# Kernel optimization log

Measured on AMD Instinct MI355X. Metric: run time of the kernel, lower is better.

Reference implementation:

```python
"""One inference step of a 2-layer YOCO-style hybrid decoder: layer 0 is a Hawk/Griffin RG-LRU recurrent block,
layer 1 is a stick-breaking attention block that reads one K/V computed once from the residual stream after
the last RG-LRU layer. Every layer is a single gated mixer sub-layer with sandwich RMSNorm:
    x <- x + RMSNorm_post(mixer(RMSNorm_pre(x)))

Inputs:
  x_prompt   (BATCH, SEQ, D_MODEL)           new sequences, positions 0..SEQ-1
  x_sample   (DEC_BATCH, DEC_SEQ, D_MODEL)   new tokens at positions PAST_LEN..PAST_LEN+DEC_SEQ-1
  cache_k    (N_PHYS_PAGES, PAGE_SIZE, KV_HEADS, HEAD_DIM)  paged shared K pool
  cache_v    (N_PHYS_PAGES, PAGE_SIZE, KV_HEADS, HEAD_DIM)  paged shared V pool
  state_conv (DEC_BATCH, N_A_LAYERS, CONV_W-1, D_RNN)       last conv input rows per RG-LRU layer
  state_h    (DEC_BATCH, N_A_LAYERS, D_RNN)                 RG-LRU hidden state per RG-LRU layer
  page_table (DEC_BATCH, N_PAGES) int32, N_PAGES = PAST_LEN // PAGE_SIZE
  weights (see setup_inputs)

Output tuple:
  (y_prompt        (BATCH, SEQ, D_MODEL),
   y_sample        (DEC_BATCH, DEC_SEQ, D_MODEL),
   state_conv_prompt (BATCH, N_A_LAYERS, CONV_W-1, D_RNN),
   state_h_prompt    (BATCH, N_A_LAYERS, D_RNN),
   cache_k_prompt    (BATCH, SEQ, KV_HEADS, HEAD_DIM),
   cache_v_prompt    (BATCH, SEQ, KV_HEADS, HEAD_DIM),
   state_conv_sample (DEC_BATCH, N_A_LAYERS, CONV_W-1, D_RNN),
   state_h_sample    (DEC_BATCH, N_A_LAYERS, D_RNN),
   cache_k_sample    (DEC_BATCH, DEC_SEQ, KV_HEADS, HEAD_DIM),
   cache_v_sample    (DEC_BATCH, DEC_SEQ, KV_HEADS, HEAD_DIM))
"""
import math
import jax, jax.numpy as jnp
from jax import lax

D_MODEL = 2048
BATCH = 2
SEQ = 4096
DEPTH = 2
DEC_BATCH = 32
DEC_SEQ = 4
PAST_LEN = 8192
PAGE_SIZE = 128

N_A_LAYERS = DEPTH // 2
N_B_LAYERS = DEPTH - N_A_LAYERS
D_RNN = (D_MODEL * 5) // 4
LRU_BLOCK = 256
N_LRU_BLOCKS = D_RNN // LRU_BLOCK
CONV_W = 4
LRU_C = 8.0
HEAD_DIM = 128
N_HEADS = D_MODEL // HEAD_DIM
KV_HEADS = 4
GROUP = N_HEADS // KV_HEADS
ATT_WIDTH = N_HEADS * HEAD_DIM
KV_WIDTH = KV_HEADS * HEAD_DIM
Q_BLOCK = 128
LOGIT_BIAS_INIT = -8.0
EPS = 1e-6


def rms_norm(x, g):
    xf = x.astype(jnp.float32)
    y = xf * lax.rsqrt(jnp.mean(xf * xf, axis=-1, keepdims=True) + EPS)
    return (y * g.astype(jnp.float32)).astype(x.dtype)


def rglru_mixer(u, conv_buf, h0, w_in, conv_w, conv_b, w_r, b_r, w_i, b_i, lam, w_out):
    """u (B,T,D); conv_buf (B,CONV_W-1,D_RNN); h0 (B,D_RNN). Returns out (B,T,D), new buf, final h."""
    B, T, _ = u.shape
    proj = u @ w_in
    xr, gate = proj[..., :D_RNN], proj[..., D_RNN:]
    xpad = jnp.concatenate([conv_buf.astype(xr.dtype), xr], axis=1)
    xc = conv_b + xpad[:, 0:T] * conv_w[0]
    for k in range(1, CONV_W):
        xc = xc + xpad[:, k:k + T] * conv_w[k]
    new_buf = xpad[:, T:]
    xb = xc.reshape(B, T, N_LRU_BLOCKS, LRU_BLOCK)
    r = jax.nn.sigmoid(jnp.einsum('btnc,ncd->btnd', xb, w_r).reshape(B, T, D_RNN) + b_r)
    i = jax.nn.sigmoid(jnp.einsum('btnc,ncd->btnd', xb, w_i).reshape(B, T, D_RNN) + b_i)
    log_a = -LRU_C * r.astype(jnp.float32) * jax.nn.softplus(-lam.astype(jnp.float32))
    a = jnp.exp(log_a)
    b = jnp.sqrt(-jnp.expm1(2.0 * log_a)) * (i * xc).astype(jnp.float32)

    def step(h, ab):
        a_t, b_t = ab
        h = a_t * h + b_t
        return h, h

    h_last, hs = lax.scan(step, h0.astype(jnp.float32),
                          (jnp.swapaxes(a, 0, 1), jnp.swapaxes(b, 0, 1)))
    y = jnp.swapaxes(hs, 0, 1).astype(u.dtype) * jax.nn.silu(gate)
    return y @ w_out, new_buf, h_last


def stick_breaking_block(qb, qpos, k, v, kpos, bias):
    """qb (B,QB,KV,G,dh); qpos (QB,); k,v (B,S,KV,dh); kpos (S,); bias (KV,G). Strictly causal stick-breaking."""
    z = jnp.einsum('bqkgd,bskd->bkgqs', qb, k).astype(jnp.float32) / math.sqrt(HEAD_DIM)
    z = z + bias.astype(jnp.float32)[None, :, :, None, None]
    mask = kpos[None, :] < qpos[:, None]
    log_keep = jnp.where(mask, jax.nn.log_sigmoid(-z), 0.0)
    suffix = lax.cumsum(log_keep, axis=4, reverse=True) - log_keep
    attn = jnp.where(mask, jnp.exp(jax.nn.log_sigmoid(z) + suffix), 0.0)
    o = jnp.einsum('bkgqs,bskd->bqkgd', attn.astype(v.dtype), v)
    return o.reshape(qb.shape[0], qb.shape[1], ATT_WIDTH)


def stick_breaking_mixer(u, k, v, q_pos, k_pos, w_in, bias, w_out):
    """u (B,T,D); shared k,v (B,S,KV,dh). Query-side projection, logit bias and SiLU gate are per layer."""
    B, T, _ = u.shape
    proj = u @ w_in
    q, gate = proj[..., :ATT_WIDTH], proj[..., ATT_WIDTH:]
    qb_len = min(Q_BLOCK, T)
    n_blk = T // qb_len
    qs = q.reshape(B, n_blk, qb_len, KV_HEADS, GROUP, HEAD_DIM).transpose(1, 0, 2, 3, 4, 5)
    ps = q_pos.reshape(n_blk, qb_len)
    bias_g = bias.reshape(KV_HEADS, GROUP)
    o = lax.map(lambda a: stick_breaking_block(a[0], a[1], k, v, k_pos, bias_g), (qs, ps))
    o = jnp.swapaxes(o, 0, 1).reshape(B, T, ATT_WIDTH)
    return (o * jax.nn.silu(gate)) @ w_out


def run_group(x, conv_state, h_state, past_k, past_v, g_pre, g_post, a_w_in, a_conv_w, a_conv_b,
              a_w_r, a_b_r, a_w_i, a_b_i, a_lambda, a_w_out, kv_norm, w_k, w_v, b_w_in, b_logit, b_w_out):
    B, T, _ = x.shape
    P = past_k.shape[1]
    q_pos = P + jnp.arange(T, dtype=jnp.int32)
    k_pos = jnp.arange(P + T, dtype=jnp.int32)
    new_bufs, new_hs = [], []
    k_new = v_new = k_all = v_all = None
    for layer in range(DEPTH):
        u = rms_norm(x, g_pre[layer])
        if layer < N_A_LAYERS:
            out, buf, hl = rglru_mixer(u, conv_state[:, layer], h_state[:, layer], a_w_in[layer],
                                       a_conv_w[layer], a_conv_b[layer], a_w_r[layer], a_b_r[layer],
                                       a_w_i[layer], a_b_i[layer], a_lambda[layer], a_w_out[layer])
            new_bufs.append(buf)
            new_hs.append(hl)
        else:
            j = layer - N_A_LAYERS
            out = stick_breaking_mixer(u, k_all, v_all, q_pos, k_pos, b_w_in[j], b_logit[j], b_w_out[j])
        x = x + rms_norm(out, g_post[layer])
        if layer == N_A_LAYERS - 1:
            s = rms_norm(x, kv_norm)
            k_new = (s @ w_k).reshape(B, T, KV_HEADS, HEAD_DIM)
            v_new = (s @ w_v).reshape(B, T, KV_HEADS, HEAD_DIM)
            k_all = jnp.concatenate([past_k.astype(k_new.dtype), k_new], axis=1)
            v_all = jnp.concatenate([past_v.astype(v_new.dtype), v_new], axis=1)
    return x, jnp.stack(new_bufs, axis=1), jnp.stack(new_hs, axis=1), k_new, v_new


def setup_inputs(seed: int = 0) -> dict:
    key = jax.random.key(seed)
    ks = jax.random.split(key, 24)
    f32 = jnp.float32
    n_pages = PAST_LEN // PAGE_SIZE
    n_used = DEC_BATCH * n_pages
    n_phys = n_used + max(1, n_used // 4)
    nrm = lambda k, shape, s: jax.random.normal(k, shape, f32) * s
    x_prompt = nrm(ks[0], (BATCH, SEQ, D_MODEL), 1.0)
    x_sample = nrm(ks[1], (DEC_BATCH, DEC_SEQ, D_MODEL), 1.0)
    cache_k = nrm(ks[2], (n_phys, PAGE_SIZE, KV_HEADS, HEAD_DIM), 1.0)
    cache_v = nrm(ks[3], (n_phys, PAGE_SIZE, KV_HEADS, HEAD_DIM), 1.0)
    state_conv = nrm(ks[4], (DEC_BATCH, N_A_LAYERS, CONV_W - 1, D_RNN), 1.0)
    state_h = nrm(ks[5], (DEC_BATCH, N_A_LAYERS, D_RNN), 0.5)
    page_table = jax.random.permutation(ks[6], n_phys)[:n_used].astype(jnp.int32).reshape(DEC_BATCH, n_pages)
    g_pre = 1.0 + nrm(ks[7], (DEPTH, D_MODEL), 0.05)
    g_post = 1.0 + nrm(ks[8], (DEPTH, D_MODEL), 0.05)
    a_w_in = nrm(ks[9], (N_A_LAYERS, D_MODEL, 2 * D_RNN), D_MODEL ** -0.5)
    a_conv_w = nrm(ks[10], (N_A_LAYERS, CONV_W, D_RNN), CONV_W ** -0.5)
    a_conv_b = nrm(ks[11], (N_A_LAYERS, D_RNN), 0.01)
    a_w_r = nrm(ks[12], (N_A_LAYERS, N_LRU_BLOCKS, LRU_BLOCK, LRU_BLOCK), LRU_BLOCK ** -0.5)
    a_b_r = nrm(ks[13], (N_A_LAYERS, D_RNN), 0.01)
    a_w_i = nrm(ks[14], (N_A_LAYERS, N_LRU_BLOCKS, LRU_BLOCK, LRU_BLOCK), LRU_BLOCK ** -0.5)
    a_b_i = nrm(ks[15], (N_A_LAYERS, D_RNN), 0.01)
    a_c = jax.random.uniform(ks[16], (N_A_LAYERS, D_RNN), f32, minval=0.9, maxval=0.999)
    a_base = a_c ** (1.0 / LRU_C)
    a_lambda = jnp.log(a_base) - jnp.log1p(-a_base)
    a_w_out = nrm(ks[17], (N_A_LAYERS, D_RNN, D_MODEL), D_RNN ** -0.5)
    kv_norm = 1.0 + nrm(ks[18], (D_MODEL,), 0.05)
    w_k = nrm(ks[19], (D_MODEL, KV_WIDTH), D_MODEL ** -0.5)
    w_v = nrm(ks[20], (D_MODEL, KV_WIDTH), D_MODEL ** -0.5)
    b_w_in = nrm(ks[21], (N_B_LAYERS, D_MODEL, 2 * ATT_WIDTH), D_MODEL ** -0.5)
    b_logit = LOGIT_BIAS_INIT + nrm(ks[23], (N_B_LAYERS, N_HEADS), 0.1)
    b_w_out = nrm(ks[22], (N_B_LAYERS, ATT_WIDTH, D_MODEL), ATT_WIDTH ** -0.5)
    return {"x_prompt": x_prompt, "x_sample": x_sample, "cache_k": cache_k, "cache_v": cache_v,
            "state_conv": state_conv, "state_h": state_h, "page_table": page_table,
            "g_pre": g_pre, "g_post": g_post, "a_w_in": a_w_in, "a_conv_w": a_conv_w,
            "a_conv_b": a_conv_b, "a_w_r": a_w_r, "a_b_r": a_b_r, "a_w_i": a_w_i, "a_b_i": a_b_i,
            "a_lambda": a_lambda, "a_w_out": a_w_out, "kv_norm": kv_norm, "w_k": w_k, "w_v": w_v,
            "b_w_in": b_w_in, "b_logit": b_logit, "b_w_out": b_w_out}


def reference(x_prompt, x_sample, cache_k, cache_v, state_conv, state_h, page_table, g_pre, g_post,
              a_w_in, a_conv_w, a_conv_b, a_w_r, a_b_r, a_w_i, a_b_i, a_lambda, a_w_out, kv_norm,
              w_k, w_v, b_w_in, b_logit, b_w_out):
    weights = (g_pre, g_post, a_w_in, a_conv_w, a_conv_b, a_w_r, a_b_r, a_w_i, a_b_i, a_lambda,
               a_w_out, kv_norm, w_k, w_v, b_w_in, b_logit, b_w_out)
    Bp = x_prompt.shape[0]
    zero_conv = jnp.zeros((Bp, N_A_LAYERS, CONV_W - 1, D_RNN), x_prompt.dtype)
    zero_h = jnp.zeros((Bp, N_A_LAYERS, D_RNN), jnp.float32)
    empty_kv = jnp.zeros((Bp, 0, KV_HEADS, HEAD_DIM), x_prompt.dtype)
    y_prompt, conv_p, h_p, k_p, v_p = run_group(x_prompt, zero_conv, zero_h, empty_kv, empty_kv, *weights)
    Bs, n_pages = page_table.shape
    past_k = cache_k[page_table].reshape(Bs, n_pages * PAGE_SIZE, KV_HEADS, HEAD_DIM)
    past_v = cache_v[page_table].reshape(Bs, n_pages * PAGE_SIZE, KV_HEADS, HEAD_DIM)
    y_sample, conv_s, h_s, k_s, v_s = run_group(x_sample, state_conv, state_h, past_k, past_v, *weights)
    return (y_prompt, y_sample, conv_p, h_p, k_p, v_p, conv_s, h_s, k_s, v_s)
```

## Files before the change

### kernel.hip

```cpp
#include <hip/hip_runtime.h>
#include <cstdio>
#include <cstdint>

#ifndef MK_N_LAUNCHES
#define MK_N_LAUNCHES 1
#endif

namespace pg8 {
#define PG8_LAS __attribute__((address_space(3)))
typedef unsigned short bf16_t;
typedef short bf16x8 __attribute__((ext_vector_type(8)));
typedef float f32x4 __attribute__((ext_vector_type(4)));
typedef unsigned u32x4 __attribute__((ext_vector_type(4)));
typedef unsigned u32x2 __attribute__((ext_vector_type(2)));
constexpr int BM = 256, BK = 64, HALF = 128, HTB = HALF * BK * 2, STAGE_BYTES = 8 * HTB, NXCD = 8, WGM = 8;

__host__ __device__ __forceinline__ int lds_byte(int r, int c) { const int st = (r >> 4) * 2 + (c >> 5), rr = r & 15, cc = c & 31, ob = rr * 64 + cc * 2; return st * 1024 + (ob ^ (((ob >> 9) & 1) << 5)); }
__host__ __device__ __forceinline__ void stage_rc(int b, int& R, int& C) { const int st = b / 1024, sb = b % 1024, swz = sb ^ (((sb >> 9) & 1) << 5); R = (st >> 1) * 16 + swz / 64; C = (st & 1) * 32 + (swz % 64) / 2; }
__host__ __device__ __forceinline__ int perm32(int rho) { const int n = rho >> 4, i = rho & 15; return 8 * (i >> 2) + 4 * n + (i & 3); }

struct Unit { int pm, pn, nt, aux; const char* a; const char* b; };
struct Gemm { int lda, ldb; };

struct Order {
    int nMp, nN, nP, nS, G, c, ntP, ntS, pmS, ablk;
    const char* A; const char* B; size_t tstepA, tstepB, ksplit;
    bool sfirst = false;
    unsigned* sig = nullptr; int sig_lo = 0, sig_hi = 0;
    unsigned* wait_cnt = nullptr; unsigned wait_n = 0;
    __device__ void init(const bf16_t* A_, const bf16_t* B_, int lda, int ldb, int nMp_, int nN_, int K, int nsplit, int pmS_, int ablk_, int G_, int c_) {
        A = (const char*)A_; B = (const char*)B_; nMp = nMp_; nN = nN_; nP = nMp * nN; nS = nN * nsplit; G = G_; c = c_; ntP = K / BK; ntS = K / nsplit / BK; pmS = pmS_; ablk = ablk_;
        tstepA = (size_t)BM * lda * 2; tstepB = (size_t)BM * ldb * 2; ksplit = (size_t)(K / nsplit) * 2; }
    __device__ bool next(int i, Unit& u) const {
        const long L0 = (long)i * G + c; if (L0 >= nP + nS) return false;
        const long L = sfirst ? (L0 < nS ? nP + L0 : L0 - nS) : L0;
        if (L < nP) {
            int wgid = (int)L; { const int q = nP / NXCD, r = nP % NXCD, xcd = wgid % NXCD, off = wgid / NXCD; wgid = (xcd < r ? xcd * (q + 1) : r * (q + 1) + (xcd - r) * q) + off; }
            const int nig = WGM * nN, gid = wgid / nig, fm = gid * WGM, gsz = (nMp - fm) < WGM ? (nMp - fm) : WGM;
            u.pm = fm + ((wgid % nig) % gsz); u.pn = (wgid % nig) / gsz; u.nt = ntP; u.aux = 0;
            u.a = A + (size_t)u.pm * tstepA + (ablk ? (size_t)(u.pn >> 1) * 512 : (size_t)0); u.b = B + (size_t)u.pn * tstepB;
        } else {
            const int j = (int)L - nP; u.pn = j % nN; u.aux = j / nN; u.pm = pmS; u.nt = ntS;
            u.a = A + (size_t)pmS * tstepA + (size_t)u.aux * ksplit + (ablk ? (size_t)(u.pn >> 1) * 512 : (size_t)0); u.b = B + (size_t)u.pn * tstepB + (size_t)u.aux * ksplit;
        }
        return true;
    }
    __device__ __forceinline__ void a_ready(const Unit& u) const {
        if (wait_cnt && u.pm == pmS) {
            for (unsigned sp = 0; __hip_atomic_load(wait_cnt, __ATOMIC_RELAXED, __HIP_MEMORY_SCOPE_AGENT) < wait_n && sp < (1u << 20); ++sp) __builtin_amdgcn_s_sleep(2);
            __builtin_amdgcn_fence(__ATOMIC_ACQUIRE, "agent");
            asm volatile("s_waitcnt vmcnt(0)" ::: "memory");
        } }
    __device__ __forceinline__ void done(const Unit& u) const {
        if (sig && u.pm == pmS && u.pn >= sig_lo && u.pn < sig_hi) {
            asm volatile("s_waitcnt vmcnt(0)" ::: "memory");
            if ((threadIdx.x & 63) == 0) { __builtin_amdgcn_fence(__ATOMIC_RELEASE, "agent"); asm volatile("s_waitcnt vmcnt(0)" ::: "memory"); (void)__hip_atomic_fetch_add(sig, 1u, __ATOMIC_RELAXED, __HIP_MEMORY_SCOPE_AGENT); } } }
};

__device__ __forceinline__ unsigned cvt_pk_bf16(float lo, float hi) { unsigned r; asm volatile("v_cvt_pk_bf16_f32 %0, %1, %2" : "=v"(r) : "v"(lo), "v"(hi)); return r; }

template <class Epi, class Sched, bool ALIGN_EPI = false, bool SP2 = false>
__device__ __forceinline__ void gemm_phase(PG8_LAS unsigned char* lds, const Gemm g, const Sched& S, const Epi& E) {
    int tid_ = threadIdx.x; asm volatile("" : "+v"(tid_));
    const int tid = tid_, wid = __builtin_amdgcn_readfirstlane(tid >> 6), lane = tid & 63, wr = wid >> 2, wc = wid & 3, fr = lane & 15, fq = lane >> 4;
    unsigned voffA[2], voffB[2];
#pragma unroll
    for (int i = 0; i < 2; ++i) { int R, C; stage_rc(tid * 16 + i * 8192, R, C); const int Rb = Epi::PERM ? ((R & ~31) + perm32(R & 31)) : R;
        const int Ra = Epi::PERMA ? ((R & ~63) + 4 * (R & 15) + ((R >> 4) & 3)) : R;
        voffA[i] = (unsigned)(Ra * g.lda + C) * 2u; voffB[i] = (unsigned)(Rb * g.ldb + C) * 2u; }
    const size_t kstep = (size_t)(BK * 2);
    const size_t hstepA = (size_t)HALF * g.lda * 2, hstepB = (size_t)HALF * g.ldb * 2;
    const unsigned ldsw = (unsigned)wid * 1024u;
    const int aoff = lds_byte(wr * 64 + fr, fq * 8), boff = lds_byte(wc * 32 + fr, fq * 8);
#define PG8_SA(b, h) (((b) * 2 + (h)) * HTB)
#define PG8_SB(b, h) ((4 + (b) * 2 + (h)) * HTB)
#define PG8_STAGE(bufoff, gbase, voff) do { _Pragma("unroll") for (int _i = 0; _i < 2; ++_i) \
        __builtin_amdgcn_global_load_lds((const unsigned*)((const char*)(gbase) + (voff)[_i]), (PG8_LAS unsigned*)(lds + (bufoff) + ldsw + _i * 8192), 16, 0, 0); } while (0)
#define PG8_LDA(dst, b, h) do { _Pragma("unroll") for (int m = 0; m < 4; ++m) _Pragma("unroll") for (int k = 0; k < 2; ++k) dst[m][k] = *(const PG8_LAS bf16x8*)(lds + PG8_SA(b, h) + aoff + m * 2048 + k * 1024); } while (0)
#define PG8_LDB(dst, b, h) do { _Pragma("unroll") for (int n = 0; n < 2; ++n) _Pragma("unroll") for (int k = 0; k < 2; ++k) dst[n][k] = *(const PG8_LAS bf16x8*)(lds + PG8_SB(b, h) + boff + n * 2048 + k * 1024); } while (0)
#define PG8_MMA(ai, bj, At, Bt) do { __builtin_amdgcn_s_setprio(1); _Pragma("unroll") for (int m = 0; m < 4; ++m) _Pragma("unroll") for (int n = 0; n < 2; ++n) _Pragma("unroll") for (int k = 0; k < 2; ++k) \
        acc[ai][bj][m][n] = __builtin_amdgcn_mfma_f32_16x16x32_bf16(Bt[n][k], At[m][k], acc[ai][bj][m][n], 0, 0, 0); __builtin_amdgcn_s_setprio(0); } while (0)
#define PG8_WAIT_V(n) asm volatile("s_waitcnt vmcnt(" #n ")" ::: "memory")
#define PG8_WAIT_L(n) asm volatile("s_waitcnt lgkmcnt(" #n ")" ::: "memory")
#define PG8_BAR __builtin_amdgcn_s_barrier()
#define PG8_SCHED __builtin_amdgcn_sched_barrier(0)
    Unit cur, nxt; int ui = 0;
    if (!S.next(0, cur)) return;
// ... 74 lines not shown
        cur = nxt; cA = nA; cB = nB; ++ui;
        if constexpr (ALIGN_EPI) { if (wr == 1) PG8_BAR; }
    }
    PG8_WAIT_V(0);
    if constexpr (!ALIGN_EPI) { if (wr == 0) PG8_BAR; }
    PG8_BAR;
#undef PG8_SA
#undef PG8_SB
#undef PG8_STAGE
#undef PG8_LDA
#undef PG8_LDB
#undef PG8_MMA
#undef PG8_WAIT_V
#undef PG8_WAIT_L
#undef PG8_BAR
#undef PG8_SCHED
}
}

constexpr int NWAVES = 8;
constexpr int N_LAUNCHES = MK_N_LAUNCHES;
constexpr int NPHASE = 13;
constexpr int DM = 2048, SEQ = 4096, MPROMPT = 8192, MSAMP = 128, MREAL = 8320, MPAD = 8448;
constexpr int DR = 2560;
constexpr int HD = 128, KVW = 512;
constexpr int NPG = 64;
constexpr float EPS = 1e-6f;
constexpr float LOG2E = 1.4426950408889634f;
constexpr float QSCALE = 1.4426950408889634f / 11.313708498984761f;
constexpr float MASKV = -1.0e30f;
constexpr size_t O_YP = 0, O_YS = 16777216, O_CVP = 17039360, O_HP = 17054720, O_KP = 17059840, O_VP = 21254144, O_CVS = 25448448, O_HS = 25694208, O_KS = 25776128, O_VS = 25841664, O_END = 25907200;
constexpr size_t MiB = 1u << 20;
#if defined(PROBE_EXTRA) || MK_N_LAUNCHES != 1
constexpr size_t WS_CTL = 0, CTL_ZERO_BYTES = 1 * MiB;
#else
constexpr size_t WS_CTL = 0, CTL_ZERO_BYTES = (size_t)(4096 + 3456) * 4;
#endif
constexpr size_t WS_W1T = 2 * MiB, WS_WGT = 22 * MiB, WS_W3T = 25 * MiB, WS_W4T = 35 * MiB, WS_W5T = 55 * MiB;
constexpr size_t WS_CL = 63 * MiB, WS_SA = 64 * MiB, WS_SB = 65 * MiB, WS_LT = 66 * MiB, WS_PO = 67 * MiB;
constexpr size_t WS_XN = 84 * MiB, WS_XR = 117 * MiB, WS_GT = 159 * MiB, WS_XC = 201 * MiB, WS_Y = 243 * MiB;
constexpr size_t WS_AL = 285 * MiB, WS_BB = 368 * MiB, WS_OUT = 451 * MiB, WS_X1 = 517 * MiB;
constexpr size_t WS_KB = 583 * MiB, WS_VT = 592 * MiB, WS_QB = 600 * MiB, WS_G2 = 633 * MiB, WS_AO = 666 * MiB, WS_OUTS = 700 * MiB, WS_END = 724 * MiB;
constexpr int CW_BAR = 4096;
constexpr int CW_SIG = 2048;
constexpr int CW_CMB = 1024;
constexpr int RING_OFF = 0, RING_BYTES = 131072;
constexpr int LDSCTL_OFF = RING_BYTES, MISC_OFF = LDSCTL_OFF + 320;
constexpr int LDS_BYTES = 147456;

#define GAS __attribute__((address_space(1)))
#define LAS __attribute__((address_space(3)))
typedef unsigned short bf16;
typedef unsigned v4u __attribute__((ext_vector_type(4)));
typedef unsigned v2u __attribute__((ext_vector_type(2)));
typedef float f32x4 __attribute__((ext_vector_type(4)));
typedef float f32x16 __attribute__((ext_vector_type(16)));
typedef short bf16x8 __attribute__((ext_vector_type(8)));
typedef short s16x4 __attribute__((ext_vector_type(4)));
typedef GAS unsigned gu32;
#define RLX_AGENT __ATOMIC_RELAXED, __HIP_MEMORY_SCOPE_AGENT
#define LDS_WAIT() asm volatile("s_waitcnt lgkmcnt(0)" ::: "memory")
__device__ __forceinline__ unsigned f2bf(float f) { unsigned u = __builtin_bit_cast(unsigned, f); return (u + 0x7fffu + ((u >> 16) & 1u)) >> 16; }
typedef float f32x2_t __attribute__((ext_vector_type(2))); typedef __bf16 bf16x2_t __attribute__((ext_vector_type(2)));
__device__ __forceinline__ unsigned pk2(float lo, float hi) { f32x2_t v = {lo, hi}; bf16x2_t b = __builtin_convertvector(v, bf16x2_t); return __builtin_bit_cast(unsigned, b); }
__device__ __forceinline__ float bf2f(unsigned short b) { return __builtin_bit_cast(float, (unsigned)b << 16); }
__device__ __forceinline__ float bflo(unsigned w) { return __builtin_bit_cast(float, w << 16); }
__device__ __forceinline__ float bfhi(unsigned w) { return __builtin_bit_cast(float, w & 0xffff0000u); }
__device__ __forceinline__ float ex2(float x) { return __builtin_amdgcn_exp2f(x); }
__device__ __forceinline__ float lg2(float x) { return __builtin_amdgcn_logf(x); }
__device__ __forceinline__ float sigmoid_f(float x) { return __builtin_amdgcn_rcpf(1.f + ex2(-LOG2E * x)); }
__device__ __forceinline__ float silu_f(float x) { return x * sigmoid_f(x); }

#define XB_TMO      128
#define XB_XCNT(j)  (256  + 64 * (j))
#define XB_XSUB(j)  (1280 + 64 * (j))
#define XB_XGEN(j)  (2304 + 64 * (j))
// ... 127 lines not shown
        for (int ai = 0; ai < 2; ++ai)
#pragma unroll
            for (int n = 0; n < 2; ++n) {
                const f32x4 br = *(const f32x4*)(b_r + chb + 16 * n), bi = *(const f32x4*)(b_i + chb + 16 * n), c4 = *(const f32x4*)(cl + chb + 16 * n);
                float As[4] = {1.f, 1.f, 1.f, 1.f}, Bs[4] = {0.f, 0.f, 0.f, 0.f};
#pragma unroll
                for (int m = 0; m < 4; ++m) { const size_t ro = (size_t)(trow + ai * 128 + m) * DR + chb + 16 * n;
                    const v2u xw = *(const v2u*)(XC + ro);
                    const float xc[4] = {bflo(xw.x), bfhi(xw.x), bflo(xw.y), bfhi(xw.y)};
                    const f32x4 ar = acc[ai][0][m][n] + br, ig = acc[ai][1][m][n] + bi;
                    v4u w;
#pragma unroll
                    for (int j = 0; j < 4; ++j) { const float r = sigmoid_f(ar[j]), ii = sigmoid_f(ig[j]); const float la = r * c4[j], a = ex2(la); const float om = __builtin_fmaf(-a, a, 1.0f);
                        const float bb = __builtin_amdgcn_sqrtf(__builtin_fmaxf(om, 0.f)) * ii * xc[j];
                        w[j] = pk2(la, bb);
                        Bs[j] = a * Bs[j] + bb; As[j] *= a; }
                    *(v4u*)(AB + ro) = w; }
#pragma unroll
                for (int j = 0; j < 4; ++j)
#pragma unroll
                    for (int sh = 1; sh < 16; sh <<= 1) { const float Al = dpp_shr(1.0f, As[j], sh), Bl = dpp_shr(0.0f, Bs[j], sh); Bs[j] = Bl * As[j] + Bs[j]; As[j] = Al * As[j]; }
                if (fr == 15) {
#pragma unroll
                    for (int j = 0; j < 4; ++j) { LAS float* p = xch + ((ai * 2 + wr) * 128 + chl + 16 * n + j) * 2; p[0] = As[j]; p[1] = Bs[j]; } }
            }
        asm volatile("s_waitcnt lgkmcnt(0)" ::: "memory"); __builtin_amdgcn_s_barrier(); asm volatile("" ::: "memory");
        const int t = (wr * 4 + wc) * 64 + fq * 16 + fr;
        if (t < 256 && u.pm < 32) { const int ai = t >> 7, c = t & 127; const LAS float* p0 = xch + ((ai * 2 + 0) * 128 + c) * 2; const LAS float* p1 = xch + ((ai * 2 + 1) * 128 + c) * 2;
            const float A0 = p0[0], B0 = p0[1], A1 = p1[0], B1 = p1[1];
            const size_t so = (size_t)((u.pm >> 4) * 32 + (u.pm & 15) * 2 + ai) * DR + u.pn * 128 + c;
            SA[so] = A0 * A1; SB[so] = B0 * A1 + B1; }
    }
};
struct EpiG4 {
    static constexpr bool PERM = false, AFTER_DRAIN = false, PERMA = false;
    float* out; bf16* KB; bf16* VT; bf16* QB; bf16* G2;
    __device__ __forceinline__ void operator()(const f32x4 (&acc)[2][2][4][2], const Unit& u, int wr, int wc, int fr, int fq) const {
        const int row0 = u.pm * 256 + wr * 64 + fr, pn = u.pn;
#pragma unroll
        for (int ai = 0; ai < 2; ++ai)
#pragma unroll
            for (int m = 0; m < 4; ++m) { const int row = row0 + ai * 128 + m * 16;
#pragma unroll
                for (int bj = 0; bj < 2; ++bj)
#pragma unroll
                    for (int n = 0; n < 2; ++n) { const int col = pn * 256 + bj * 128 + wc * 32 + n * 16 + 4 * fq; const f32x4 v = acc[ai][bj][m][n];
                        if (pn < 2) { const int cc = col;
                            if (row < MPROMPT) { *(f32x4*)(out + O_KP + (size_t)row * KVW + cc) = v; v2u w; w.x = pk2(v[0], v[1]); w.y = pk2(v[2], v[3]); *(v2u*)(KB + (size_t)row * KVW + cc) = w; }
                            else if (row < MREAL) *(f32x4*)(out + O_KS + (size_t)(row - MPROMPT) * KVW + cc) = v;
                        } else if (pn < 4) { const int cc = col - 512;
                            if (row < MPROMPT) { *(f32x4*)(out + O_VP + (size_t)row * KVW + cc) = v; const int b = row >> 12, t0 = row & 4095, t = (t0 & ~12) | ((t0 & 4) << 1) | ((t0 & 8) >> 1);
                                bf16* vt = VT + ((size_t)(b * 4 + (cc >> 7)) * 128 + (cc & 127)) * SEQ + t;
#pragma unroll
                                for (int j = 0; j < 4; ++j) vt[(size_t)j * SEQ] = (bf16)f2bf(v[j]); }
                            else if (row < MREAL) *(f32x4*)(out + O_VS + (size_t)(row - MPROMPT) * KVW + cc) = v;
                        } else if (pn < 12) { v2u w; w.x = pk2(v[0], v[1]); w.y = pk2(v[2], v[3]); *(v2u*)(QB + (size_t)row * DM + (col - 1024)) = w;
                        } else { v2u w; w.x = pk2(silu_f(v[0]), silu_f(v[1])); w.y = pk2(silu_f(v[2]), silu_f(v[3])); *(v2u*)(G2 + (size_t)row * DM + (col - 3072)) = w; } } }
    }
};

__device__ __forceinline__ float wave_sum(float v) {
#pragma unroll
    for (int o = 1; o < 64; o <<= 1) v += __shfl_xor(v, o);
    return v;
}
__device__ __forceinline__ void tr_item(const float* W, int ldw, int K, int nblk, bf16* WT, int item, const float* gain, float scale, LAS float* scr, int lane) {
    const int kb = item / nblk, nb = item % nblk, k0 = 64 * kb, n0 = 32 * nb;
    float wv[32];
#pragma unroll
    for (int i = 0; i < 32; ++i) wv[i] = W[(size_t)(k0 + 2 * i + (lane >> 5)) * ldw + n0 + (lane & 31)];
#pragma unroll
    for (int i = 0; i < 32; ++i) { const int kk = 2 * i + (lane >> 5); const float g = gain ? gain[k0 + kk] * scale : scale; scr[kk * 33 + (lane & 31)] = wv[i] * g; }
    LDS_WAIT(); asm volatile("" ::: "memory");
    const int c = lane & 7;
#pragma unroll
    for (int j = 0; j < 4; ++j) { const int n = (lane >> 3) + 8 * j; const LAS float* s = scr + (8 * c) * 33 + n;
        v4u o; o.x = pk2(s[0 * 33], s[1 * 33]); o.y = pk2(s[2 * 33], s[3 * 33]); o.z = pk2(s[4 * 33], s[5 * 33]); o.w = pk2(s[6 * 33], s[7 * 33]);
        *(GAS v4u*)(WT + (size_t)(n0 + n) * K + k0 + 8 * c) = o; }
    LDS_WAIT(); asm volatile("" ::: "memory");
// ... 260 lines not shown
    float R = 0.f; f32x4 O = (f32x4){0.f, 0.f, 0.f, 0.f};
#pragma unroll
    for (int j = 3; j >= 0; --j) {
        const f32x4 k4 = *(const f32x4*)(out + O_KS + (size_t)(sb * 4 + j) * KVW + kvh * HD + d);
        float part = (q4[0] * k4[0] + q4[1] * k4[1]) + (q4[2] * k4[2] + q4[3] * k4[3]);
#pragma unroll
        for (int s = 1; s < 32; s <<= 1) part += __shfl_xor(part, s);
        if (j < itok) { const float z = part + bias2, L = lg2(1.0f + ex2(z)); R -= L; const float P = ex2(z + R);
            const f32x4 v4 = *(const f32x4*)(out + O_VS + (size_t)(sb * 4 + j) * KVW + kvh * HD + d); O += v4 * P; }
    }
    for (int c = 15; c >= 0; --c) { const float w = ex2(R); const f32x4 po = *(const f32x4*)(PO + ((size_t)(pair * 16 + c) * 16 + n) * HD + d); O += po * w; R += LT[(pair * 16 + c) * 16 + n]; }
    const v2u gw = *(const v2u*)(G2 + qoff);
    v2u w; w.x = pk2(O[0] * bflo(gw.x), O[1] * bfhi(gw.x)); w.y = pk2(O[2] * bflo(gw.y), O[3] * bfhi(gw.y));
    *(v2u*)(AO + qoff) = w;
}
}

struct Args { const float* in[24]; float* out; unsigned char* ws; int ph_lo, ph_hi, li, mode; };
__global__ void __launch_bounds__(NWAVES * 64, 2) yoco_fwd(Args args) {
    extern __shared__ __attribute__((aligned(16))) unsigned char lds_raw[];
    LAS unsigned char* lds = (LAS unsigned char*)lds_raw;
    volatile LAS unsigned* MISC = (volatile LAS unsigned*)(lds + MISC_OFF);
    const int tid0 = threadIdx.x;
    const int G = gridDim.x; const int bx = blockIdx.x; const int vcu = (G % 8 == 0) ? (bx % 8) * (G / 8) + bx / 8 : bx;
    unsigned char* ws = args.ws; float* out = args.out;
    gu32* ctl = (gu32*)(ws + WS_CTL);
    const float* x_prompt = args.in[0]; const float* x_sample = args.in[1]; const float* cache_k = args.in[2]; const float* cache_v = args.in[3];
    const float* state_conv = args.in[4]; const float* state_h = args.in[5]; const int* page_table = (const int*)args.in[6];
    const float* g_pre = args.in[7]; const float* g_post = args.in[8]; const float* a_w_in = args.in[9]; const float* a_conv_w = args.in[10]; const float* a_conv_b = args.in[11];
    const float* a_w_r = args.in[12]; const float* a_b_r = args.in[13]; const float* a_w_i = args.in[14]; const float* a_b_i = args.in[15]; const float* a_lambda = args.in[16];
    const float* a_w_out = args.in[17]; const float* kv_norm = args.in[18]; const float* w_k = args.in[19]; const float* w_v = args.in[20]; const float* b_w_in = args.in[21];
    const float* b_logit = args.in[22]; const float* b_w_out = args.in[23];
    bf16* W1T = (bf16*)(ws + WS_W1T); bf16* WGT = (bf16*)(ws + WS_WGT); bf16* W3T = (bf16*)(ws + WS_W3T); bf16* W4T = (bf16*)(ws + WS_W4T); bf16* W5T = (bf16*)(ws + WS_W5T);
    float* CL = (float*)(ws + WS_CL); float* SA = (float*)(ws + WS_SA); float* SB = (float*)(ws + WS_SB); float* LT = (float*)(ws + WS_LT); float* PO = (float*)(ws + WS_PO);
    bf16* XN = (bf16*)(ws + WS_XN); bf16* XR = (bf16*)(ws + WS_XR); bf16* GT = (bf16*)(ws + WS_GT); bf16* XC = (bf16*)(ws + WS_XC); bf16* Y = (bf16*)(ws + WS_Y);
    unsigned* AB = (unsigned*)(ws + WS_AL); bf16* OUTB = (bf16*)(ws + WS_OUT); float* OUTS = (float*)(ws + WS_OUTS); bf16* X1B = (bf16*)(ws + WS_X1);
    bf16* KB = (bf16*)(ws + WS_KB); bf16* VT = (bf16*)(ws + WS_VT); bf16* QB = (bf16*)(ws + WS_QB); bf16* G2 = (bf16*)(ws + WS_G2); bf16* AO = (bf16*)(ws + WS_AO);

    for (int u = tid0; u < (LDS_BYTES - LDSCTL_OFF) / 4; u += NWAVES * 64) ((LAS unsigned*)(lds + LDSCTL_OFF))[u] = 0u;
    __syncthreads();
    const int lo = args.ph_lo, hi = args.ph_hi;
    XcdBarrier bar; bar.bar = (unsigned*)(ctl + CW_BAR) + args.li * XCD_BAR_WORDS; bar.x = 0; bar.st = nullptr;
    if (hi - lo > 1) bar = xcd_barrier_post((unsigned*)(ctl + CW_BAR) + args.li * XCD_BAR_WORDS, MISC + 8);
#define GRID_BAR() xcd_barrier(bar)
#ifndef TEST_ONLY_PHASE
#define TEST_ONLY_PHASE -1
#endif
#define IN(k) ((TEST_ONLY_PHASE < 0 || TEST_ONLY_PHASE == (k)) && lo <= (k) && (k) < hi)
#define BOTH(k) (IN(k) && IN((k) + 1))
    const int NGW = G * NWAVES, NGT = G * NWAVES * 64;
#define EARLY_S(G_, bx_) ((G_) == 256 && (bx_) >= 660 - 2 * 256)
#define PHASE_IDS() int tid_p = threadIdx.x; asm volatile("" : "+v"(tid_p)); const int tid = tid_p, lane = tid & 63, wave = __builtin_amdgcn_readfirstlane(tid >> 6), gw = vcu * NWAVES + wave, gt = vcu * (NWAVES * 64) + tid; (void)lane; (void)gw; (void)gt

    if (IN(0)) {
        PHASE_IDS();
        LAS float* scr = (LAS float*)(lds + RING_OFF + wave * 16384);
        constexpr int I_W1 = 32 * 160, I_WG = 40 * 16, NITEMS = I_W1 + I_WG;
        for (int it = gw; it < NITEMS; it += NGW) {
            int r = it;
            if (r < I_W1) { tr_item(a_w_in, 5120, 2048, 160, W1T, r, g_pre, 1.0f, scr, lane); continue; } r -= I_W1;
            const int sm = r >> 4, hb = sm >> 1, gi = sm & 1, nb = hb >> 1, hf = hb & 1;
            tr_item((gi ? a_w_i : a_w_r) + (size_t)nb * 65536 + 128 * hf, 256, 256, 4, WGT + (size_t)(hb * 256 + gi * 128) * 256, r & 15, nullptr, 1.0f, scr, lane);
        }
        for (int ch = gt; ch < DR; ch += NGT) CL[ch] = -8.0f * LOG2E * log1pf(expf(-a_lambda[ch]));
        for (int m = gw; m < MPAD; m += NGW) {
            bf16* orow = XN + (size_t)m * DM;
            if (m < MREAL) { const float* xr = (m < MPROMPT) ? x_prompt + (size_t)m * DM : x_sample + (size_t)(m - MPROMPT) * DM;
// ... 71 lines not shown
        EpiLru E{XC, AB, a_b_r, a_b_i, CL, SA, SB, (LAS float*)(lds + LDSCTL_OFF + 1024)};
        pg8::gemm_phase<EpiLru, pg8::Order, true, true>(lds + RING_OFF, g, S, E);
        if (BOTH(3)) GRID_BAR();
    }
    if (IN(5)) {
        PHASE_IDS();
        for (int task = gt; task < 96 * (DR / 2); task += NGT) {
            if (task >= 64 * (DR / 2)) {
                const int ts = task - 64 * (DR / 2), sb = ts / (DR / 2), ch = 2 * (ts % (DR / 2)); const f32x2_t h0s = *(const f32x2_t*)(state_h + (size_t)sb * DR + ch); float h[2] = {h0s.x, h0s.y};
#pragma unroll
                for (int i = 0; i < 4; ++i) { const size_t o = (size_t)(MPROMPT + sb * 4 + i) * DR + ch; const v2u w = *(const v2u*)(AB + o); const unsigned g = *(const unsigned*)(GT + o);
                    h[0] = ex2(bflo(w.x)) * h[0] + bfhi(w.x); h[1] = ex2(bflo(w.y)) * h[1] + bfhi(w.y); *(unsigned*)(Y + o) = pk2(h[0] * bflo(g), h[1] * bfhi(g)); }
                *(f32x2_t*)(out + O_HS + (size_t)sb * DR + ch) = (f32x2_t){h[0], h[1]};
                continue; }
            const int bc = task / (DR / 2), ch = 2 * (task % (DR / 2)), b = bc >> 5, c = bc & 31; const size_t m0 = (size_t)b * SEQ + c * 128;
            float h0 = 0.f, h1 = 0.f;
            for (int cc0 = 0; cc0 < c; cc0 += 8) {
                f32x2_t sa[8], sb2[8];
#pragma unroll
                for (int j = 0; j < 8; ++j) { const int cc = (cc0 + j < c) ? cc0 + j : c - 1; sa[j] = *(const f32x2_t*)(SA + (size_t)(b * 32 + cc) * DR + ch); sb2[j] = *(const f32x2_t*)(SB + (size_t)(b * 32 + cc) * DR + ch); }
#pragma unroll
                for (int j = 0; j < 8; ++j) if (cc0 + j < c) { h0 = sa[j].x * h0 + sb2[j].x; h1 = sa[j].y * h1 + sb2[j].y; } }
            const unsigned* ap = AB + m0 * DR + ch; const bf16* gp = GT + m0 * DR + ch; bf16* yp = Y + m0 * DR + ch;
            for (int t = 0; t < 128; t += 16) { v2u w[16]; unsigned gg[16];
#pragma unroll
                for (int j = 0; j < 16; ++j) { w[j] = *(const v2u*)(ap + (size_t)(t + j) * DR); gg[j] = *(const unsigned*)(gp + (size_t)(t + j) * DR); }
#pragma unroll
                for (int j = 0; j < 16; ++j) { h0 = ex2(bflo(w[j].x)) * h0 + bfhi(w[j].x); h1 = ex2(bflo(w[j].y)) * h1 + bfhi(w[j].y); *(unsigned*)(yp + (size_t)(t + j) * DR) = pk2(h0 * bflo(gg[j]), h1 * bfhi(gg[j])); } }
            if (c == 31) *(f32x2_t*)(out + O_HP + (size_t)b * DR + ch) = (f32x2_t){h0, h1};
        }
        if (BOTH(5)) GRID_BAR();
    }
    if (IN(6)) {
        pg8::Gemm g{DR, DR}; pg8::Order S; S.init(Y, W3T, DR, DR, 32, 8, DR, 10, 32, 0, G, bx);
        EpiOut E{OUTB, OUTS, DM};
        pg8::gemm_phase<EpiOut, pg8::Order, true, true>(lds + RING_OFF, g, S, E);
        if (BOTH(6)) GRID_BAR();
    }
    if (IN(7)) {
        PHASE_IDS();
        f32x4 gp[8]; load_row8(g_post, lane, gp);
        for (int m = gw; m < MREAL; m += NGW) {
            const float* xr = (m < MPROMPT) ? x_prompt + (size_t)m * DM : x_sample + (size_t)(m - MPROMPT) * DM;
            f32x4 o[8], x[8]; load_row8(xr, lane, x);
            if (m < MPROMPT) load_row8_bf16(OUTB + (size_t)m * DM, lane, o);
            else { load_row8(OUTS + (size_t)(m - MPROMPT) * DM, lane, o);
                for (int sp = 1; sp < 10; ++sp) { f32x4 t[8]; load_row8(OUTS + ((size_t)sp * 256 + (m - MPROMPT)) * DM, lane, t);
#pragma unroll
                    for (int j = 0; j < 8; ++j) o[j] += t[j]; } }
            const float rs = 1.0f / sqrtf(wave_sum(sumsq8(o)) * (1.0f / DM) + EPS);
#pragma unroll
            for (int j = 0; j < 8; ++j) x[j] = x[j] + o[j] * rs * gp[j];
            store_row8_bf16(X1B + (size_t)m * DM, lane, x, 1.0f);
            const float rs2 = 1.0f / sqrtf(wave_sum(sumsq8(x)) * (1.0f / DM) + EPS);
            store_row8_bf16(XN + (size_t)m * DM, lane, x, rs2);
        }
        if (BOTH(7)) GRID_BAR();
    }
    if (IN(8)) {
        unsigned* sig = (unsigned*)(ctl + CW_SIG + 64 * args.li);
        pg8::Gemm g{2048, 2048}; pg8::Order S; S.init(XN, W4T, 2048, 2048, 32, 20, 2048, 1, 32, 0, G, bx);
        S.sfirst = true; S.sig = sig; S.sig_lo = 4; S.sig_hi = 12;
        EpiG4 E{out, KB, VT, QB, G2};
        pg8::gemm_phase<EpiG4, pg8::Order, true, true>(lds + RING_OFF, g, S, E);
        if (EARLY_S(G, bx)) {
            PHASE_IDS();
            for (unsigned sp = 0; __hip_atomic_load(sig, __ATOMIC_RELAXED, __HIP_MEMORY_SCOPE_AGENT) < 64u && sp < (1u << 20); ++sp) __builtin_amdgcn_s_sleep(2);
            __builtin_amdgcn_fence(__ATOMIC_ACQUIRE, "agent");
            asm volatile("s_waitcnt vmcnt(0)" ::: "memory");
            if (wave < 4) for (int g8 = gw; g8 < 2048; g8 += NGW) { const int j = g8 >> 2; sba::s_waveunit((((j >> 4) * 4 + (g8 & 3)) << 4) | (j & 15), cache_k, cache_v, page_table, QB, b_logit, PO, LT, lds + RING_OFF + wave * 8704); }
        }
        if (BOTH(8)) GRID_BAR();
    }
    if (IN(9)) {
        PHASE_IDS();
        const int spos = (vcu % 5 == 0) ? 0 : (vcu % 5 == 4) ? 2 : 1;
        const bool early = EARLY_S(G, bx);
        for (int step = 0; step < 3; ++step) {
            if (step == spos && !(args.mode & 1) && (!early || wave >= 4)) for (int g8 = gw; g8 < 2048; g8 += NGW) { const int j = g8 >> 2; sba::s_waveunit((((j >> 4) * 4 + (g8 & 3)) << 4) | (j & 15), cache_k, cache_v, page_table, QB, b_logit, PO, LT, lds + RING_OFF + wave * 8704); }
            if (step == spos && !(args.mode & 1)) __syncthreads();
            if (step < 2 && !(args.mode & 2)) {
                if (G == 256) {
                    const int x = vcu >> 5, j = vcu & 31, t = j >> 2, b = x >> 2, h = (x & 3) * 4 + (j & 3);
                    const int qa = (t == 0) ? 13 : (t == 1) ? 12 : (t == 2) ? 11 : (t == 3) ? 8 : (t == 4) ? 7 : (t == 5) ? 15 : (t == 6) ? 14 : 10;
                    const int qc = (t == 0) ? 0 : (t == 1) ? 1 : (t == 2) ? 2 : (t == 3) ? 5 : (t == 4) ? 6 : (t == 5) ? 3 : (t == 6) ? 4 : 9;
                    const float bias2 = b_logit[h] * LOG2E; const bool longfirst = (j & 1) == 0;
                    sba::p_unit(b, h, ((step == 0) == longfirst) ? qa : qc, QB, KB, VT, G2, AO, bias2, lds + RING_OFF);
                } else for (int pu = vcu; pu < 256; pu += G) {
                    const int bh = pu >> 3, s = pu & 7, b = bh >> 4, h = bh & 15; const float bias2 = b_logit[h] * LOG2E; const bool longfirst = (pu & 1) == 0;
                    sba::p_unit(b, h, ((step == 0) == longfirst) ? 15 - s : s, QB, KB, VT, G2, AO, bias2, lds + RING_OFF);
                }
            }
        }
        if (BOTH(9)) GRID_BAR();
    }
    if (IN(11)) {
// ... 58 lines not shown
```

Baseline: 1.049 ms.

## Fuse post-RMSNorm residual into out-projection GEMM epilogue and defer pre-norm scaling

Removes the separate row-wise normalization phase after the RG-LRU output projection. The GEMM epilogue now computes per-row sum-of-squares partials across column tiles, exchanges them through global atomics to apply post-RMSNorm and the residual add, and writes the sum-of-squares of the new residual. The next GEMM reads the un-normalized residual and applies the pre-norm scale in its own epilogue, since the per-row scale commutes with the matmul. This saves one full pass over the activations and a grid barrier. In exchange it adds inter-workgroup spin-waits inside the epilogue, a dedicated tail path for the split-K sample rows, and a new control-word layout.

```diff
diff --git a/kernel.hip b/kernel.hip
--- a/kernel.hip
+++ b/kernel.hip
@@ -26,6 +26,7 @@
     int nMp, nN, nP, nS, G, c, ntP, ntS, pmS, ablk;
     const char* A; const char* B; size_t tstepA, tstepB, ksplit;
     bool sfirst = false;
+    bool sig_wg = false;
     unsigned* sig = nullptr; int sig_lo = 0, sig_hi = 0;
     unsigned* wait_cnt = nullptr; unsigned wait_n = 0;
     __device__ void init(const bf16_t* A_, const bf16_t* B_, int lda, int ldb, int nMp_, int nN_, int K, int nsplit, int pmS_, int ablk_, int G_, int c_) {
@@ -52,7 +53,10 @@
             asm volatile("s_waitcnt vmcnt(0)" ::: "memory");
         } }
     __device__ __forceinline__ void done(const Unit& u) const {
-        if (sig && u.pm == pmS && u.pn >= sig_lo && u.pn < sig_hi) {
+        if (sig && sig_wg && u.pm == pmS && u.pn >= sig_lo && u.pn < sig_hi) {
+            asm volatile("s_waitcnt vmcnt(0)" ::: "memory"); __syncthreads();
+            if (threadIdx.x == 0) { __builtin_amdgcn_fence(__ATOMIC_RELEASE, "agent"); asm volatile("s_waitcnt vmcnt(0)" ::: "memory"); (void)__hip_atomic_fetch_add(sig, 1u, __ATOMIC_RELAXED, __HIP_MEMORY_SCOPE_AGENT); }
+        } else if (sig && u.pm == pmS && u.pn >= sig_lo && u.pn < sig_hi) {
             asm volatile("s_waitcnt vmcnt(0)" ::: "memory");
             if ((threadIdx.x & 63) == 0) { __builtin_amdgcn_fence(__ATOMIC_RELEASE, "agent"); asm volatile("s_waitcnt vmcnt(0)" ::: "memory"); (void)__hip_atomic_fetch_add(sig, 1u, __ATOMIC_RELAXED, __HIP_MEMORY_SCOPE_AGENT); } } }
 };
@@ -193,16 +197,19 @@
 constexpr size_t O_YP = 0, O_YS = 16777216, O_CVP = 17039360, O_HP = 17054720, O_KP = 17059840, O_VP = 21254144, O_CVS = 25448448, O_HS = 25694208, O_KS = 25776128, O_VS = 25841664, O_END = 25907200;
 constexpr size_t MiB = 1u << 20;
 #if defined(PROBE_EXTRA) || MK_N_LAUNCHES != 1
+constexpr int CW_PAN = 200000;
 constexpr size_t WS_CTL = 0, CTL_ZERO_BYTES = 1 * MiB;
 #else
-constexpr size_t WS_CTL = 0, CTL_ZERO_BYTES = (size_t)(4096 + 3456) * 4;
+constexpr int CW_PAN = 8192;
+constexpr size_t WS_CTL = 0, CTL_ZERO_BYTES = (size_t)(8192 + 1024) * 4;
 #endif
 constexpr size_t WS_W1T = 2 * MiB, WS_WGT = 22 * MiB, WS_W3T = 25 * MiB, WS_W4T = 35 * MiB, WS_W5T = 55 * MiB;
 constexpr size_t WS_CL = 63 * MiB, WS_SA = 64 * MiB, WS_SB = 65 * MiB, WS_LT = 66 * MiB, WS_PO = 67 * MiB;
 constexpr size_t WS_XN = 84 * MiB, WS_XR = 117 * MiB, WS_GT = 159 * MiB, WS_XC = 201 * MiB, WS_Y = 243 * MiB;
 constexpr size_t WS_AL = 285 * MiB, WS_BB = 368 * MiB, WS_OUT = 451 * MiB, WS_X1 = 517 * MiB;
-constexpr size_t WS_KB = 583 * MiB, WS_VT = 592 * MiB, WS_QB = 600 * MiB, WS_G2 = 633 * MiB, WS_AO = 666 * MiB, WS_OUTS = 700 * MiB, WS_END = 724 * MiB;
+constexpr size_t WS_KB = 583 * MiB, WS_VT = 592 * MiB, WS_QB = 600 * MiB, WS_G2 = 633 * MiB, WS_AO = 666 * MiB, WS_OUTS = 700 * MiB, WS_XB = 724 * MiB, WS_SQ2 = 726 * MiB, WS_END = 728 * MiB;
 constexpr int CW_BAR = 4096;
+constexpr int CW_SGA = 3584, CW_SGB = 3840;
 constexpr int CW_SIG = 2048;
 constexpr int CW_CMB = 1024;
 constexpr int RING_OFF = 0, RING_BYTES = 131072;
@@ -396,19 +403,92 @@
             SA[so] = A0 * A1; SB[so] = B0 * A1 + B1; }
     }
 };
+
+template <int LAYER>
+struct EpiNorm {
+    static constexpr bool PERM = true, AFTER_DRAIN = false, PERMA = false;
+    unsigned char* ws; const float* xf; float* yo; const float* gain; int li; LAS float* tab;
+    __device__ __forceinline__ void operator()(const f32x4 (&acc)[2][2][4][2], const Unit& u, int wr, int wc, int fr_, int fq) const {
+        int fr = fr_; asm volatile("" : "+v"(fr));
+        const int row0 = wr * 64 + fr, col0 = u.pn * 256 + wc * 32 + 8 * fq; constexpr int ldc = DM;
+        bf16* x1b = (bf16*)(ws + WS_X1); float* sq2 = (float*)(ws + WS_SQ2); float* OS = (float*)(ws + WS_OUTS); float* xb = (float*)(ws + WS_XB) + (size_t)LAYER * 65536;
+        unsigned* cnt = (unsigned*)(ws + WS_CTL) + CW_PAN + (li * 2 + LAYER) * 512;
+        if (u.pm == 32) { float* base = OS + (size_t)u.aux * 256 * ldc;
+#pragma unroll
+            for (int ai = 0; ai < 2; ++ai)
+#pragma unroll
+                for (int m = 0; m < 4; ++m) { float* rowp = base + (size_t)(row0 + ai * 128 + m * 16) * ldc + col0;
+#pragma unroll
+                    for (int bj = 0; bj < 2; ++bj) { *(f32x4*)(rowp + bj * 128) = acc[ai][bj][m][0]; *(f32x4*)(rowp + bj * 128 + 4) = acc[ai][bj][m][1]; } }
+            return; }
+        const int lane = fq * 16 + fr, wid = wr * 4 + wc;
+        LAS float* P = tab; LAS float* Sr = tab + 2048;
+#pragma unroll
+        for (int ai = 0; ai < 2; ++ai)
+#pragma unroll
+            for (int m = 0; m < 4; ++m) { float q = 0.f;
+#pragma unroll
+                for (int bj = 0; bj < 2; ++bj)
+#pragma unroll
+                    for (int n = 0; n < 2; ++n) { const f32x4 v = acc[ai][bj][m][n]; q += (v[0] * v[0] + v[1] * v[1]) + (v[2] * v[2] + v[3] * v[3]); }
+                q += __shfl_xor(q, 16); q += __shfl_xor(q, 32);
+                if (fq == 0) P[(ai * 128 + row0 + m * 16) * 8 + wc] = q; }
+        asm volatile("s_waitcnt lgkmcnt(0)" ::: "memory"); __builtin_amdgcn_s_barrier(); asm volatile("" ::: "memory");
+        const int prow = wid * 32 + (lane & 31);
+        if (lane < 32) { const float t = (P[prow * 8] + P[prow * 8 + 1]) + (P[prow * 8 + 2] + P[prow * 8 + 3]);
+            __hip_atomic_store(xb + ((size_t)(u.pm * 256 + prow) * 8 + u.pn), t, __ATOMIC_RELAXED, __HIP_MEMORY_SCOPE_AGENT); }
+        asm volatile("s_waitcnt vmcnt(0)" ::: "memory");
+        if (lane == 0) (void)__hip_atomic_fetch_add(cnt + 16 * u.pm, 1u, __ATOMIC_RELAXED, __HIP_MEMORY_SCOPE_AGENT);
+        if (wid == 0) { for (unsigned sp = 0; __hip_atomic_load(cnt + 16 * u.pm, __ATOMIC_RELAXED, __HIP_MEMORY_SCOPE_AGENT) < 64u && sp < (1u << 20); ++sp) __builtin_amdgcn_s_sleep(2);
+            __builtin_amdgcn_fence(__ATOMIC_ACQUIRE, "agent"); }
+        asm volatile("s_waitcnt vmcnt(0) lgkmcnt(0)" ::: "memory"); __builtin_amdgcn_s_barrier(); asm volatile("" ::: "memory");
+        if (lane < 32) { const float* sl = xb + (size_t)(u.pm * 256 + prow) * 8; float t = 0.f;
+#pragma unroll
+            for (int k = 0; k < 8; ++k) t += __hip_atomic_load(sl + k, __ATOMIC_RELAXED, __HIP_MEMORY_SCOPE_AGENT);
+            Sr[prow] = 1.0f / sqrtf(t * (1.0f / DM) + EPS); }
+        asm volatile("s_waitcnt lgkmcnt(0)" ::: "memory"); __builtin_amdgcn_s_barrier(); asm volatile("" ::: "memory");
+#pragma unroll
+        for (int bj = 0; bj < 2; ++bj) { const f32x4 g0 = *(const f32x4*)(gain + col0 + bj * 128), g1 = *(const f32x4*)(gain + col0 + bj * 128 + 4);
+#pragma unroll
+            for (int ai = 0; ai < 2; ++ai) {
+                f32x4 rx0[4], rx1[4]; v4u rxb[4];
+#pragma unroll
+                for (int m = 0; m < 4; ++m) { const size_t off = (size_t)(u.pm * 256 + ai * 128 + row0 + m * 16) * DM + col0 + bj * 128;
+                    if (LAYER == 0) { rx0[m] = *(const f32x4*)(xf + off); rx1[m] = *(const f32x4*)(xf + off + 4); } else rxb[m] = *(const v4u*)(x1b + off); }
+#pragma unroll
+                for (int m = 0; m < 4; ++m) { const int r = ai * 128 + row0 + m * 16; const float rs = Sr[r]; const size_t off = (size_t)(u.pm * 256 + r) * DM + col0 + bj * 128;
+                    const f32x4 a0 = acc[ai][bj][m][0] * rs * g0, a1 = acc[ai][bj][m][1] * rs * g1;
+                    if (LAYER == 0) { const f32x4 x0 = rx0[m] + a0, x1 = rx1[m] + a1;
+                        v4u w; w.x = pk2(x0[0], x0[1]); w.y = pk2(x0[2], x0[3]); w.z = pk2(x1[0], x1[1]); w.w = pk2(x1[2], x1[3]); *(v4u*)(x1b + off) = w;
+                        float q = (x0[0] * x0[0] + x0[1] * x0[1]) + (x0[2] * x0[2] + x0[3] * x0[3]) + (x1[0] * x1[0] + x1[1] * x1[1]) + (x1[2] * x1[2] + x1[3] * x1[3]);
+                        q += __shfl_xor(q, 16); q += __shfl_xor(q, 32); if (fq == 0) P[r * 8 + bj * 4 + wc] = q;
+                    } else { const v4u xw = rxb[m];
+                        *(f32x4*)(yo + off) = (f32x4){bflo(xw.x), bfhi(xw.x), bflo(xw.y), bfhi(xw.y)} + a0; *(f32x4*)(yo + off + 4) = (f32x4){bflo(xw.z), bfhi(xw.z), bflo(xw.w), bfhi(xw.w)} + a1; } }
+                asm volatile("" ::: "memory"); } }
+        if (LAYER == 0) {
+            asm volatile("s_waitcnt lgkmcnt(0)" ::: "memory"); __builtin_amdgcn_s_barrier(); asm volatile("" ::: "memory");
+            if (lane < 32) { const LAS float* p = P + prow * 8; sq2[(size_t)(u.pm * 256 + prow) * 8 + u.pn] = ((p[0] + p[1]) + (p[2] + p[3])) + ((p[4] + p[5]) + (p[6] + p[7])); } }
+    }
+};
 struct EpiG4 {
     static constexpr bool PERM = false, AFTER_DRAIN = false, PERMA = false;
-    float* out; bf16* KB; bf16* VT; bf16* QB; bf16* G2;
+    float* out; bf16* KB; bf16* VT; bf16* QB; bf16* G2; const float* sq2;
     __device__ __forceinline__ void operator()(const f32x4 (&acc)[2][2][4][2], const Unit& u, int wr, int wc, int fr, int fq) const {
         const int row0 = u.pm * 256 + wr * 64 + fr, pn = u.pn;
+        float rsr[2][4];
 #pragma unroll
         for (int ai = 0; ai < 2; ++ai)
 #pragma unroll
+            for (int m = 0; m < 4; ++m) { const int row = row0 + ai * 128 + m * 16; rsr[ai][m] = 0.f;
+                if (row < MREAL) { const f32x4 a = *(const f32x4*)(sq2 + (size_t)row * 8), b = *(const f32x4*)(sq2 + (size_t)row * 8 + 4); rsr[ai][m] = 1.0f / sqrtf(((a[0] + a[1]) + (a[2] + a[3]) + (b[0] + b[1]) + (b[2] + b[3])) * (1.0f / DM) + EPS); } }
+#pragma unroll
+        for (int ai = 0; ai < 2; ++ai)
+#pragma unroll
             for (int m = 0; m < 4; ++m) { const int row = row0 + ai * 128 + m * 16;
 #pragma unroll
                 for (int bj = 0; bj < 2; ++bj)
 #pragma unroll
-                    for (int n = 0; n < 2; ++n) { const int col = pn * 256 + bj * 128 + wc * 32 + n * 16 + 4 * fq; const f32x4 v = acc[ai][bj][m][n];
+                    for (int n = 0; n < 2; ++n) { const int col = pn * 256 + bj * 128 + wc * 32 + n * 16 + 4 * fq; const f32x4 v = acc[ai][bj][m][n] * rsr[ai][m];
                         if (pn < 2) { const int cc = col;
                             if (row < MPROMPT) { *(f32x4*)(out + O_KP + (size_t)row * KVW + cc) = v; v2u w; w.x = pk2(v[0], v[1]); w.y = pk2(v[2], v[3]); *(v2u*)(KB + (size_t)row * KVW + cc) = w; }
                             else if (row < MREAL) *(f32x4*)(out + O_KS + (size_t)(row - MPROMPT) * KVW + cc) = v;
@@ -735,7 +815,7 @@
     const float* a_w_out = args.in[17]; const float* kv_norm = args.in[18]; const float* w_k = args.in[19]; const float* w_v = args.in[20]; const float* b_w_in = args.in[21];
     const float* b_logit = args.in[22]; const float* b_w_out = args.in[23];
     bf16* W1T = (bf16*)(ws + WS_W1T); bf16* WGT = (bf16*)(ws + WS_WGT); bf16* W3T = (bf16*)(ws + WS_W3T); bf16* W4T = (bf16*)(ws + WS_W4T); bf16* W5T = (bf16*)(ws + WS_W5T);
-    float* CL = (float*)(ws + WS_CL); float* SA = (float*)(ws + WS_SA); float* SB = (float*)(ws + WS_SB); float* LT = (float*)(ws + WS_LT); float* PO = (float*)(ws + WS_PO);
+    float* CL = (float*)(ws + WS_CL); float* SA = (float*)(ws + WS_SA); float* SB = (float*)(ws + WS_SB); float* LT = (float*)(ws + WS_LT); float* PO = (float*)(ws + WS_PO); float* XB = (float*)(ws + WS_XB); float* SQ2 = (float*)(ws + WS_SQ2);
     bf16* XN = (bf16*)(ws + WS_XN); bf16* XR = (bf16*)(ws + WS_XR); bf16* GT = (bf16*)(ws + WS_GT); bf16* XC = (bf16*)(ws + WS_XC); bf16* Y = (bf16*)(ws + WS_Y);
     unsigned* AB = (unsigned*)(ws + WS_AL); bf16* OUTB = (bf16*)(ws + WS_OUT); float* OUTS = (float*)(ws + WS_OUTS); bf16* X1B = (bf16*)(ws + WS_X1);
     bf16* KB = (bf16*)(ws + WS_KB); bf16* VT = (bf16*)(ws + WS_VT); bf16* QB = (bf16*)(ws + WS_QB); bf16* G2 = (bf16*)(ws + WS_G2); bf16* AO = (bf16*)(ws + WS_AO);
@@ -873,36 +953,41 @@
         if (BOTH(5)) GRID_BAR();
     }
     if (IN(6)) {
+        unsigned* sga = (unsigned*)(ctl + CW_SGA);
         pg8::Gemm g{DR, DR}; pg8::Order S; S.init(Y, W3T, DR, DR, 32, 8, DR, 10, 32, 0, G, bx);
-        EpiOut E{OUTB, OUTS, DM};
-        pg8::gemm_phase<EpiOut, pg8::Order, true, true>(lds + RING_OFF, g, S, E);
+        S.sig = sga; S.sig_lo = 0; S.sig_hi = 8; S.sig_wg = true;
+        EpiNorm<0> E{ws, x_prompt, nullptr, g_post, args.li, (LAS float*)(lds + LDSCTL_OFF + 1024)};
+        pg8::gemm_phase<EpiNorm<0>, pg8::Order, true, true>(lds + RING_OFF, g, S, E);
+        if (bx >= G - 128) {
+            PHASE_IDS();
+            LAS float* red = (LAS float*)(lds + LDSCTL_OFF + 1024);
+            if (wave == 0) { for (unsigned sp = 0; __hip_atomic_load(sga, __ATOMIC_RELAXED, __HIP_MEMORY_SCOPE_AGENT) < 80u && sp < (1u << 20); ++sp) __builtin_amdgcn_s_sleep(2);
+                __builtin_amdgcn_fence(__ATOMIC_ACQUIRE, "agent"); asm volatile("s_waitcnt vmcnt(0)" ::: "memory"); }
+            __syncthreads();
+            const int ms = bx - (G - 128), m = MPROMPT + ms, c4 = wave * 256 + lane * 4;
+            f32x4 t[10];
+#pragma unroll
+            for (int sp = 0; sp < 10; ++sp) t[sp] = *(const f32x4*)(OUTS + ((size_t)sp * 256 + ms) * DM + c4);
+            const f32x4 xv = *(const f32x4*)(x_sample + (size_t)ms * DM + c4), gv = *(const f32x4*)(g_post + c4);
+            f32x4 o = t[0];
+#pragma unroll
+            for (int sp = 1; sp < 10; ++sp) o += t[sp];
+            const float q = wave_sum((o[0] * o[0] + o[1] * o[1]) + (o[2] * o[2] + o[3] * o[3]));
+            if (lane == 0) red[wave] = q;
+            __syncthreads();
+            const float rs = 1.0f / sqrtf((((red[0] + red[1]) + (red[2] + red[3])) + ((red[4] + red[5]) + (red[6] + red[7]))) * (1.0f / DM) + EPS);
+            const f32x4 x1 = xv + o * rs * gv;
+            *(v2u*)(X1B + (size_t)m * DM + c4) = (v2u){pk2(x1[0], x1[1]), pk2(x1[2], x1[3])};
+            const float q2 = wave_sum((x1[0] * x1[0] + x1[1] * x1[1]) + (x1[2] * x1[2] + x1[3] * x1[3]));
+            if (lane == 0) SQ2[(size_t)m * 8 + wave] = q2;
+        }
         if (BOTH(6)) GRID_BAR();
-    }
-    if (IN(7)) {
-        PHASE_IDS();
-        f32x4 gp[8]; load_row8(g_post, lane, gp);
-        for (int m = gw; m < MREAL; m += NGW) {
-            const float* xr = (m < MPROMPT) ? x_prompt + (size_t)m * DM : x_sample + (size_t)(m - MPROMPT) * DM;
-            f32x4 o[8], x[8]; load_row8(xr, lane, x);
-            if (m < MPROMPT) load_row8_bf16(OUTB + (size_t)m * DM, lane, o);
-            else { load_row8(OUTS + (size_t)(m - MPROMPT) * DM, lane, o);
-                for (int sp = 1; sp < 10; ++sp) { f32x4 t[8]; load_row8(OUTS + ((size_t)sp * 256 + (m - MPROMPT)) * DM, lane, t);
-#pragma unroll
-                    for (int j = 0; j < 8; ++j) o[j] += t[j]; } }
-            const float rs = 1.0f / sqrtf(wave_sum(sumsq8(o)) * (1.0f / DM) + EPS);
-#pragma unroll
-            for (int j = 0; j < 8; ++j) x[j] = x[j] + o[j] * rs * gp[j];
-            store_row8_bf16(X1B + (size_t)m * DM, lane, x, 1.0f);
-            const float rs2 = 1.0f / sqrtf(wave_sum(sumsq8(x)) * (1.0f / DM) + EPS);
-            store_row8_bf16(XN + (size_t)m * DM, lane, x, rs2);
-        }
-        if (BOTH(7)) GRID_BAR();
     }
     if (IN(8)) {
         unsigned* sig = (unsigned*)(ctl + CW_SIG + 64 * args.li);
-        pg8::Gemm g{2048, 2048}; pg8::Order S; S.init(XN, W4T, 2048, 2048, 32, 20, 2048, 1, 32, 0, G, bx);
+        pg8::Gemm g{2048, 2048}; pg8::Order S; S.init(X1B, W4T, 2048, 2048, 32, 20, 2048, 1, 32, 0, G, bx);
         S.sfirst = true; S.sig = sig; S.sig_lo = 4; S.sig_hi = 12;
-        EpiG4 E{out, KB, VT, QB, G2};
+        EpiG4 E{out, KB, VT, QB, G2, SQ2};
         pg8::gemm_phase<EpiG4, pg8::Order, true, true>(lds + RING_OFF, g, S, E);
         if (EARLY_S(G, bx)) {
             PHASE_IDS();
```

After: 1.024 ms. -2.4%, faster.
